# Kernel tuning notes

Measured on AMD Instinct MI355X. Metric: run time of the kernel, lower is better.

## Reference

```python
"""Interleaved hybrid decoder trunk: four pre-norm residual layers; layer i uses token mixer (i mod 4) and every layer ends with a gated ConvFFN.
Mixers: 0 multi-scale causal pooling (PoolFormer), 1 diagonal complex SSM (S5), 2 RG-LRU recurrent block (Hawk/Griffin), 3 stick-breaking attention with QK-norm.
Input x: (BATCH, SEQ, D_MODEL) float32. Output: (BATCH, SEQ, D_MODEL).
"""
import math
import jax, jax.numpy as jnp
from jax import lax

D_MODEL = 1024
BATCH = 16
SEQ = 2048
DEPTH = 4

N_MIXERS = 4
EPS = 1e-6
POOL_WINDOWS = (2, 4, 8, 16)
POOL_GROUP = D_MODEL // len(POOL_WINDOWS)
S5_GROUP = 16
S5_GROUPS = D_MODEL // S5_GROUP
S5_STATE = 64
S5_DT_MIN = 1e-3
S5_DT_MAX = 1e-1
LRU_WIDTH = D_MODEL
LRU_BLOCKS = 4
LRU_BLOCK = LRU_WIDTH // LRU_BLOCKS
LRU_CONV = 4
LRU_C = 8.0
SB_HEADS = 16
SB_HEAD_DIM = D_MODEL // SB_HEADS
SB_Q_BLOCK = 128
FFN_HIDDEN = 2816
FFN_CONV = 3


def n_layers_of(m):
    return len(range(m, DEPTH, N_MIXERS))


def rms_norm(x, g):
    xf = x.astype(jnp.float32)
    y = xf * lax.rsqrt(jnp.mean(xf * xf, axis=-1, keepdims=True) + EPS)
    return (y * g.astype(jnp.float32)).astype(x.dtype)


def causal_depthwise_conv(x, w, b):
    k_width = w.shape[0]
    seq = x.shape[1]
    xp = jnp.pad(x, ((0, 0), (k_width - 1, 0), (0, 0)))
    y = b
    for k in range(k_width):
        y = y + w[k] * xp[:, k:k + seq]
    return y


def linear_scan_combine(left, right):
    a_l, b_l = left
    a_r, b_r = right
    return a_r * a_l, a_r * b_l + b_r


def pool_mixer(x, w, b, scale):
    bsz, seq, _ = x.shape
    xf = x.astype(jnp.float32)
    cs = jnp.pad(jnp.cumsum(xf, axis=1), ((0, 0), (1, 0), (0, 0)))
    pos = jnp.arange(seq)
    groups = []
    for gi, w_len in enumerate(POOL_WINDOWS):
        c = cs[..., gi * POOL_GROUP:(gi + 1) * POOL_GROUP]
        lo = jnp.maximum(pos + 1 - w_len, 0)
        window_sum = c[:, 1:] - jnp.take(c, lo, axis=1)
        count = (pos + 1 - lo).astype(jnp.float32)[:, None]
        groups.append(window_sum / count - xf[..., gi * POOL_GROUP:(gi + 1) * POOL_GROUP])
    d = jnp.stack(groups, axis=2)
    y = jnp.einsum('bsgc,gcd->bsgd', d, w.astype(jnp.float32)).reshape(bsz, seq, D_MODEL) + b
    return (scale * y).astype(x.dtype)


def s5_mixer(x, lam_re, lam_im, log_dt, b_re, b_im, c_re, c_im, d_skip, w_out, b_out):
    f32 = jnp.float32
    bsz, seq, _ = x.shape
    xf = x.astype(f32)
    u = xf.reshape(bsz, seq, S5_GROUPS, S5_GROUP)
    lam = lax.complex(jnp.minimum(lam_re.astype(f32), -1e-4), lam_im.astype(f32))
    dt = jnp.exp(log_dt.astype(f32))[:, None]
    lam_bar = jnp.exp(lam * dt)
    b_bar = ((lam_bar - 1.0) / lam)[..., None] * lax.complex(b_re.astype(f32), b_im.astype(f32))
    bu = lax.complex(jnp.einsum('bsgh,gph->bsgp', u, jnp.real(b_bar)),
                     jnp.einsum('bsgh,gph->bsgp', u, jnp.imag(b_bar)))
    a = jnp.broadcast_to(lam_bar, (seq,) + lam_bar.shape)[None]
    _, states = lax.associative_scan(linear_scan_combine, (a, bu), axis=1)
    y = (jnp.einsum('bsgp,ghp->bsgh', jnp.real(states), c_re.astype(f32))
         - jnp.einsum('bsgp,ghp->bsgh', jnp.imag(states), c_im.astype(f32)))
    y = y.reshape(bsz, seq, D_MODEL) + d_skip.astype(f32) * xf
    y = jax.nn.gelu(y).astype(x.dtype)
    val, gate = jnp.split(y @ w_out + b_out, 2, axis=-1)
    return val * jax.nn.sigmoid(gate)


def rglru_mixer(x, w_in, conv_w, conv_b, w_a, b_a, w_x, b_x, lam, w_out):
    f32 = jnp.float32
    bsz, seq, _ = x.shape
    gate_branch, rec = jnp.split(x @ w_in, 2, axis=-1)
    rec = causal_depthwise_conv(rec, conv_w, conv_b).astype(f32)
    rb = rec.reshape(bsz, seq, LRU_BLOCKS, LRU_BLOCK)
    r = jax.nn.sigmoid(jnp.einsum('bsnc,ncd->bsnd', rb, w_a.astype(f32)).reshape(bsz, seq, LRU_WIDTH) + b_a)
    i = jax.nn.sigmoid(jnp.einsum('bsnc,ncd->bsnd', rb, w_x.astype(f32)).reshape(bsz, seq, LRU_WIDTH) + b_x)
    log_a = -LRU_C * r * jax.nn.softplus(-lam.astype(f32))
    a = jnp.exp(log_a)
    mult = jnp.sqrt(-jnp.expm1(2.0 * log_a))
    _, h = lax.associative_scan(linear_scan_combine, (a, mult * (i * rec)), axis=1)
    y = jax.nn.gelu(gate_branch.astype(f32)) * h
    return y.astype(x.dtype) @ w_out


def stick_breaking_mixer(x, w_qkv, q_g, k_g, w_o):
    bsz, seq, _ = x.shape
    q, k, v = jnp.split(x @ w_qkv, 3, axis=-1)
    to_heads = lambda t: t.reshape(bsz, seq, SB_HEADS, SB_HEAD_DIM).transpose(0, 2, 1, 3)
    q = rms_norm(to_heads(q), q_g)
    k = rms_norm(to_heads(k), k_g)
    v = to_heads(v)
    scale = 1.0 / math.sqrt(SB_HEAD_DIM)
    outs = []
    for start in range(0, seq, SB_Q_BLOCK):
        end = start + SB_Q_BLOCK
        kb, vb = k[:, :, :end], v[:, :, :end]
        z = jnp.einsum('bhtd,bhsd->bhts', q[:, :, start:end], kb).astype(jnp.float32) * scale
        t_pos = start + jnp.arange(SB_Q_BLOCK)[:, None]
        s_pos = jnp.arange(end)[None, :]
        mask = s_pos < t_pos
        log_1m_beta = jnp.where(mask, jax.nn.log_sigmoid(-z), 0.0)
        rest = lax.cumsum(log_1m_beta, axis=3, reverse=True) - log_1m_beta
        att = jnp.where(mask, jnp.exp(jax.nn.log_sigmoid(z) + rest), 0.0)
        outs.append(jnp.einsum('bhts,bhsd->bhtd', att.astype(v.dtype), vb))
    o = jnp.concatenate(outs, axis=2).transpose(0, 2, 1, 3).reshape(bsz, seq, D_MODEL)
    return o @ w_o


def conv_ffn(x, w_in, conv_w, conv_b, w_out):
    h = causal_depthwise_conv(x @ w_in, conv_w, conv_b)
    val, gate = jnp.split(h, 2, axis=-1)
    return (jax.nn.silu(gate) * val) @ w_out


def setup_inputs(seed: int = 0) -> dict:
    key = jax.random.key(seed)
    ks = iter(jax.random.split(key, 40))
    nrm = lambda shape, std: jax.random.normal(next(ks), shape, jnp.float32) * std
    gain = lambda shape: 1.0 + nrm(shape, 0.02)
    nA, nB, nC, nD = (n_layers_of(m) for m in range(N_MIXERS))
    G, P, H = S5_GROUPS, S5_STATE, S5_GROUP
    a0 = jax.random.uniform(next(ks), (nC, LRU_WIDTH), jnp.float32, 0.9, 0.999)
    return {
        "x": nrm((BATCH, SEQ, D_MODEL), 1.0),
        "norm_mix_g": gain((DEPTH, D_MODEL)),
        "norm_ffn_g": gain((DEPTH, D_MODEL)),
        "pool_w": nrm((nA, len(POOL_WINDOWS), POOL_GROUP, POOL_GROUP), POOL_GROUP ** -0.5),
        "pool_b": nrm((nA, D_MODEL), 0.01),
        "pool_scale": 1.0 + nrm((nA, D_MODEL), 0.1),
        "s5_lam_re": -0.5 + nrm((nA * 0 + nB, G, P), 0.01),
        "s5_lam_im": math.pi * jnp.arange(P, dtype=jnp.float32) + nrm((nB, G, P), 0.01),
        "s5_log_dt": jax.random.uniform(next(ks), (nB, G), jnp.float32, math.log(S5_DT_MIN), math.log(S5_DT_MAX)),
        "s5_b_re": nrm((nB, G, P, H), (2 * H) ** -0.5),
        "s5_b_im": nrm((nB, G, P, H), (2 * H) ** -0.5),
        "s5_c_re": nrm((nB, G, H, P), P ** -0.5),
        "s5_c_im": nrm((nB, G, H, P), P ** -0.5),
        "s5_d": nrm((nB, D_MODEL), 1.0),
        "s5_w_out": nrm((nB, D_MODEL, 2 * D_MODEL), D_MODEL ** -0.5),
        "s5_b_out": nrm((nB, 2 * D_MODEL), 0.01),
        "lru_w_in": nrm((nC, D_MODEL, 2 * LRU_WIDTH), D_MODEL ** -0.5),
        "lru_conv_w": nrm((nC, LRU_CONV, LRU_WIDTH), LRU_CONV ** -0.5),
        "lru_conv_b": nrm((nC, LRU_WIDTH), 0.01),
        "lru_w_a": nrm((nC, LRU_BLOCKS, LRU_BLOCK, LRU_BLOCK), LRU_BLOCK ** -0.5),
        "lru_b_a": nrm((nC, LRU_WIDTH), 0.01),
        "lru_w_x": nrm((nC, LRU_BLOCKS, LRU_BLOCK, LRU_BLOCK), LRU_BLOCK ** -0.5),
        "lru_b_x": nrm((nC, LRU_WIDTH), 0.01),
        "lru_lam": jnp.log(a0) - jnp.log1p(-a0),
        "lru_w_out": nrm((nC, LRU_WIDTH, D_MODEL), LRU_WIDTH ** -0.5),
        "sb_w_qkv": nrm((nD, D_MODEL, 3 * D_MODEL), D_MODEL ** -0.5),
        "sb_q_g": gain((nD, SB_HEAD_DIM)),
        "sb_k_g": gain((nD, SB_HEAD_DIM)),
        "sb_w_o": nrm((nD, D_MODEL, D_MODEL), D_MODEL ** -0.5),
        "ffn_w_in": nrm((DEPTH, D_MODEL, 2 * FFN_HIDDEN), D_MODEL ** -0.5),
        "ffn_conv_w": nrm((DEPTH, FFN_CONV, 2 * FFN_HIDDEN), FFN_CONV ** -0.5),
        "ffn_conv_b": nrm((DEPTH, 2 * FFN_HIDDEN), 0.01),
        "ffn_w_out": nrm((DEPTH, FFN_HIDDEN, D_MODEL), FFN_HIDDEN ** -0.5),
    }


def reference(x, norm_mix_g, norm_ffn_g,
              pool_w, pool_b, pool_scale,
              s5_lam_re, s5_lam_im, s5_log_dt, s5_b_re, s5_b_im, s5_c_re, s5_c_im, s5_d, s5_w_out, s5_b_out,
              lru_w_in, lru_conv_w, lru_conv_b, lru_w_a, lru_b_a, lru_w_x, lru_b_x, lru_lam, lru_w_out,
              sb_w_qkv, sb_q_g, sb_k_g, sb_w_o,
              ffn_w_in, ffn_conv_w, ffn_conv_b, ffn_w_out):
    for layer in range(DEPTH):
        m, j = layer % N_MIXERS, layer // N_MIXERS
        h = rms_norm(x, norm_mix_g[layer])
        if m == 0:
            y = pool_mixer(h, pool_w[j], pool_b[j], pool_scale[j])
        elif m == 1:
            y = s5_mixer(h, s5_lam_re[j], s5_lam_im[j], s5_log_dt[j], s5_b_re[j], s5_b_im[j],
                         s5_c_re[j], s5_c_im[j], s5_d[j], s5_w_out[j], s5_b_out[j])
        elif m == 2:
            y = rglru_mixer(h, lru_w_in[j], lru_conv_w[j], lru_conv_b[j], lru_w_a[j], lru_b_a[j],
                            lru_w_x[j], lru_b_x[j], lru_lam[j], lru_w_out[j])
        else:
            y = stick_breaking_mixer(h, sb_w_qkv[j], sb_q_g[j], sb_k_g[j], sb_w_o[j])
        x = x + y.astype(x.dtype)
        f = conv_ffn(rms_norm(x, norm_ffn_g[layer]), ffn_w_in[layer], ffn_conv_w[layer], ffn_conv_b[layer], ffn_w_out[layer])
        x = x + f.astype(x.dtype)
    return x
```

## Files before the change

### kernel.hip

```cpp
#include <hip/hip_runtime.h>
#include <hip/hip_cooperative_groups.h>
#include <cstdio>
#include <cstring>
namespace cg = cooperative_groups;

#define LAS __attribute__((address_space(3)))
typedef unsigned short bf16_t;
typedef short bf16x8 __attribute__((ext_vector_type(8)));
typedef short bf16x4 __attribute__((ext_vector_type(4)));
typedef float f32x4 __attribute__((ext_vector_type(4)));
typedef float f32x16 __attribute__((ext_vector_type(16)));
typedef unsigned u32x4 __attribute__((ext_vector_type(4)));
typedef unsigned u32x2 __attribute__((ext_vector_type(2)));

constexpr int T = 32768, D = 1024, SEQ = 2048, FH = 2816, F2 = 5632;
constexpr int NTHREADS = 512;
constexpr int LDS_BYTES = 147456;
constexpr int XCH_OFF = 131072, MISC_OFF = 131072 + 8192;
constexpr size_t MiB = 1u << 20;
constexpr size_t WS_WPOOL = 1 * MiB, WS_WS5 = 2 * MiB, WS_WLIN = 6 * MiB, WS_WGATE = 10 * MiB, WS_WLOUT = 11 * MiB,
                 WS_WQKV = 13 * MiB, WS_WWO = 19 * MiB, WS_WF1 = 21 * MiB, WS_WF2 = 65 * MiB,
                 WS_HN = 96 * MiB, WS_BIG = 160 * MiB, WS_RAW = 480 * MiB, WS_END = 492 * MiB;
constexpr size_t ACT = 64 * MiB;

// ... 106 lines not shown
            PG8_WAIT_L(8); PG8_BAR; PG8_WAIT_L(0); PG8_MMA(0, 0, At, B0); PG8_BAR; PG8_SCHED;
            PG8_LDB(B1, 1, 1); PG8_STAGE(PG8_SB(1, 0), b3, voffB);
            PG8_BAR; PG8_WAIT_L(0); PG8_MMA(0, 1, At, B1); PG8_BAR;
            PG8_LDA(At, 1, 1); PG8_STAGE(PG8_SA(1, 0), a3, voffA);
            PG8_BAR; PG8_WAIT_L(0); PG8_MMA(1, 0, At, B0); PG8_BAR; PG8_SCHED;
            PG8_STAGE(PG8_SB(1, 1), b3 + hstepB, voffB);
            PG8_WAIT_V(6); PG8_BAR; PG8_MMA(1, 1, At, B1); PG8_BAR;
        }
        E(acc, cur, wr, wc, fr, fq);
        if (!has_next) break;
#pragma unroll
        for (int a = 0; a < 2; ++a)
#pragma unroll
            for (int b = 0; b < 2; ++b)
#pragma unroll
                for (int m = 0; m < 4; ++m)
#pragma unroll
                    for (int n = 0; n < 2; ++n) acc[a][b][m][n] = (f32x4){0.f, 0.f, 0.f, 0.f};
        cur = nxt; cA = nA; cB = nB; ++ui;
    }
    PG8_WAIT_V(0);
    if (wr == 0) PG8_BAR;
    PG8_BAR;
#undef PG8_SA
#undef PG8_SB
#undef PG8_STAGE
#undef PG8_LDA
#undef PG8_LDB
#undef PG8_MMA
#undef PG8_WAIT_V
#undef PG8_WAIT_L
#undef PG8_BAR
#undef PG8_SCHED
}
}
using pg8::Unit;
typedef const f32x4 (&AccRef)[2][2][4][2];

struct EpiRes {
    static constexpr bool PERM = false;
    const float* base; float* out; const float* scale; const float* bias;
    __device__ __forceinline__ void operator()(AccRef acc, const Unit& u, int wr, int wc, int fr, int fq) const {
        const int row0 = u.pm * 256 + wr * 64 + fr, col0 = u.pn * 256 + wc * 32 + 4 * fq;
        f32x4 sv[2][2], bv[2][2];
#pragma unroll
        for (int bj = 0; bj < 2; ++bj)
#pragma unroll
            for (int n = 0; n < 2; ++n) {
                sv[bj][n] = scale ? *(const f32x4*)(scale + col0 + bj * 128 + n * 16) : (f32x4){1.f, 1.f, 1.f, 1.f};
                bv[bj][n] = bias ? *(const f32x4*)(bias + col0 + bj * 128 + n * 16) : (f32x4){0.f, 0.f, 0.f, 0.f}; }
#pragma unroll
        for (int ai = 0; ai < 2; ++ai)
#pragma unroll
            for (int m = 0; m < 4; ++m) { const size_t off = (size_t)(row0 + ai * 128 + m * 16) * D + col0;
#pragma unroll
                for (int bj = 0; bj < 2; ++bj)
#pragma unroll
                    for (int n = 0; n < 2; ++n) { const f32x4 b = *(const f32x4*)(base + off + bj * 128 + n * 16);
                        *(f32x4*)(out + off + bj * 128 + n * 16) = b + sv[bj][n] * (acc[ai][bj][m][n] + bv[bj][n]); }
                asm volatile("" ::: "memory"); }
    }
};
struct EpiGateRes {
    static constexpr bool PERM = true;
    float* x; const float* bias;
    __device__ __forceinline__ void operator()(AccRef acc, const Unit& u, int wr, int wc, int fr, int fq) const {
        const int row0 = u.pm * 256 + wr * 64 + fr, col0 = u.pn * 128 + wc * 32 + 8 * fq;
        f32x4 bv[2], bg[2];
#pragma unroll
        for (int n = 0; n < 2; ++n) { bv[n] = *(const f32x4*)(bias + col0 + 4 * n); bg[n] = *(const f32x4*)(bias + D + col0 + 4 * n); }
#pragma unroll
        for (int ai = 0; ai < 2; ++ai)
#pragma unroll
            for (int m = 0; m < 4; ++m) { float* xp = x + (size_t)(row0 + ai * 128 + m * 16) * D + col0;
#pragma unroll
                for (int n = 0; n < 2; ++n) { f32x4 xv = *(const f32x4*)(xp + 4 * n); const f32x4 v = acc[ai][0][m][n] + bv[n], gt = acc[ai][1][m][n] + bg[n];
#pragma unroll
                    for (int j = 0; j < 4; ++j) xv[j] += v[j] * sigmoidf_(gt[j]);
                    *(f32x4*)(xp + 4 * n) = xv; }
                asm volatile("" ::: "memory"); }
    }
};
struct EpiLruIn {
    static constexpr bool PERM = true;
    bf16_t* GG; bf16_t* RP;
    __device__ __forceinline__ void operator()(AccRef acc, const Unit& u, int wr, int wc, int fr, int fq) const {
        const int row0 = u.pm * 256 + wr * 64 + fr; const bool isg = u.pn < 4;
        bf16_t* dst = isg ? GG : RP; const int col0 = (u.pn & 3) * 256 + wc * 32 + 8 * fq;
#pragma unroll
        for (int ai = 0; ai < 2; ++ai)
#pragma unroll
            for (int m = 0; m < 4; ++m) { bf16_t* rp = dst + (size_t)(row0 + ai * 128 + m * 16) * D + col0;
#pragma unroll
                for (int bj = 0; bj < 2; ++bj) { f32x4 v0 = acc[ai][bj][m][0], v1 = acc[ai][bj][m][1];
                    if (isg) {
#pragma unroll
                        for (int j = 0; j < 4; ++j) { v0[j] = gelu_tanh(v0[j]); v1[j] = gelu_tanh(v1[j]); } }
                    u32x4 w; w.x = cvt_pk_bf16(v0[0], v0[1]); w.y = cvt_pk_bf16(v0[2], v0[3]); w.z = cvt_pk_bf16(v1[0], v1[1]); w.w = cvt_pk_bf16(v1[2], v1[3]);
                    *(u32x4*)(rp + bj * 128) = w; } }
    }
};
struct EpiGates {
    static constexpr bool PERM = true;
    const bf16_t* REC; bf16_t* LA; bf16_t* BV; const float* b_a; const float* b_x; const float* lam;
    __device__ __forceinline__ void operator()(AccRef acc, const Unit& u, int wr, int wc, int fr, int fq) const {
        const int row0 = u.pm * 256 + wr * 64 + fr, col0 = u.pn * 128 + wc * 32 + 8 * fq;
#pragma unroll
        for (int n = 0; n < 2; ++n) {
            const f32x4 ba = *(const f32x4*)(b_a + col0 + 4 * n), bx = *(const f32x4*)(b_x + col0 + 4 * n), l = *(const f32x4*)(lam + col0 + 4 * n);
            f32x4 k8;
#pragma unroll
            for (int j = 0; j < 4; ++j) k8[j] = -8.0f * __logf(1.0f + __expf(-l[j]));
#pragma unroll
            for (int ai = 0; ai < 2; ++ai)
#pragma unroll
                for (int m = 0; m < 4; ++m) { const size_t off = (size_t)(row0 + ai * 128 + m * 16) * D + col0 + 4 * n;
                    const u32x2 rw = *(const u32x2*)(REC + off); float lo[4], bo[4];
#pragma unroll
                    for (int j = 0; j < 4; ++j) { const unsigned w = rw[j >> 1]; const float rec = (j & 1) ? bfhi(w) : bflo(w);
                        const float r = sigmoidf_(acc[ai][0][m][n][j] + ba[j]), ig = sigmoidf_(acc[ai][1][m][n][j] + bx[j]);
                        const float la = k8[j] * r; const float mult = __builtin_sqrtf(1.0f - __expf(2.0f * la));
                        lo[j] = la; bo[j] = mult * ig * rec; }
                    *(u32x2*)(LA + off) = (u32x2){cvt_pk_bf16(lo[0], lo[1]), cvt_pk_bf16(lo[2], lo[3])}; *(u32x2*)(BV + off) = (u32x2){cvt_pk_bf16(bo[0], bo[1]), cvt_pk_bf16(bo[2], bo[3])};
                    asm volatile("" ::: "memory"); }
        }
    }
};
struct EpiQKV {
    static constexpr bool PERM = true;
    bf16_t* QKV; const float* qg; const float* kg;
    __device__ __forceinline__ void operator()(AccRef acc, const Unit& u, int wr, int wc, int fr, int fq) const {
        const int which = u.pn >> 2, row0 = u.pm * 256 + wr * 64 + fr, col0 = (u.pn & 3) * 256 + wc * 64 + 8 * fq;
        bf16_t* dst = QKV + (size_t)which * ((size_t)T * D);
        f32x4 gv[2][2];
#pragma unroll
        for (int bj = 0; bj < 2; ++bj)
#pragma unroll
            for (int n = 0; n < 2; ++n) { const f32x4 a = *(const f32x4*)(qg + 32 * bj + 8 * fq + 4 * n), b = *(const f32x4*)(kg + 32 * bj + 8 * fq + 4 * n);
                gv[bj][n] = which == 0 ? a : (which == 1 ? b : (f32x4){1.f, 1.f, 1.f, 1.f}); }
#pragma unroll
        for (int ai = 0; ai < 2; ++ai)
#pragma unroll
            for (int m = 0; m < 4; ++m) {
                float sc = 1.0f;
                if (which < 2) { float ss = 0.f;
#pragma unroll
                    for (int bj = 0; bj < 2; ++bj)
#pragma unroll
                        for (int n = 0; n < 2; ++n) { const f32x4 v = acc[ai][bj][m][n]; ss += (v[0] * v[0] + v[1] * v[1]) + (v[2] * v[2] + v[3] * v[3]); }
                    ss += __shfl_xor(ss, 16); ss += __shfl_xor(ss, 32);
                    sc = rsqrtf(ss * (1.0f / 64.0f) + 1e-6f) * (which == 0 ? 0.125f : 1.0f); }
                bf16_t* rp = dst + (size_t)(row0 + ai * 128 + m * 16) * D + col0;
#pragma unroll
                for (int bj = 0; bj < 2; ++bj) { const f32x4 v0 = acc[ai][bj][m][0] * gv[bj][0] * sc, v1 = acc[ai][bj][m][1] * gv[bj][1] * sc;
                    u32x4 w; w.x = cvt_pk_bf16(v0[0], v0[1]); w.y = cvt_pk_bf16(v0[2], v0[3]); w.z = cvt_pk_bf16(v1[0], v1[1]); w.w = cvt_pk_bf16(v1[2], v1[3]);
                    *(u32x4*)(rp + bj * 32) = w; } }
    }
};
struct EpiFfn1 {
    static constexpr bool PERM = true;
    bf16_t* Aout; const float* cw; const float* cb; float* raw; LAS float* xch;
    __device__ __forceinline__ void operator()(AccRef acc, const Unit& u, int wr, int wc, int fr, int fq) const {
        const int clb = 32 * wc + 8 * fq;
        if (fr >= 14) {
#pragma unroll
            for (int ai = 0; ai < 2; ++ai)
#pragma unroll
                for (int bj = 0; bj < 2; ++bj)
#pragma unroll
                    for (int n = 0; n < 2; ++n) *(LAS f32x4*)(xch + ((ai * 2 + wr) * 2 + (fr - 14)) * 256 + bj * 128 + clb + 4 * n) = acc[ai][bj][3][n];
        }
        float* rawu = raw + (size_t)(u.pm * 22 + u.pn) * 1024;
        if (wr == 0 && fr < 2) {
#pragma unroll
            for (int bj = 0; bj < 2; ++bj)
#pragma unroll
                for (int n = 0; n < 2; ++n) *(f32x4*)(rawu + fr * 256 + bj * 128 + clb + 4 * n) = acc[0][bj][0][n];
        }
        if (wr == 1 && fr >= 14) {
#pragma unroll
            for (int bj = 0; bj < 2; ++bj)
#pragma unroll
                for (int n = 0; n < 2; ++n) *(f32x4*)(rawu + (fr - 12) * 256 + bj * 128 + clb + 4 * n) = acc[1][bj][3][n];
        }
        asm volatile("s_waitcnt lgkmcnt(0)" ::: "memory"); __builtin_amdgcn_s_barrier(); __builtin_amdgcn_s_barrier(); asm volatile("" ::: "memory");
        const int hc0 = 128 * u.pn + clb, row0 = u.pm * 256 + wr * 64 + fr;
        const float m1 = fr == 0 ? 1.f : 0.f, m2 = fr < 2 ? 1.f : 0.f;
#pragma unroll
        for (int n = 0; n < 2; ++n) {
            const float* cv = cw + hc0 + 4 * n; const float* cg = cw + FH + hc0 + 4 * n;
            const f32x4 w0v = *(const f32x4*)(cv), w1v = *(const f32x4*)(cv + F2), w2v = *(const f32x4*)(cv + 2 * F2), bvv = *(const f32x4*)(cb + hc0 + 4 * n);
            const f32x4 w0g = *(const f32x4*)(cg), w1g = *(const f32x4*)(cg + F2), w2g = *(const f32x4*)(cg + 2 * F2), bvg = *(const f32x4*)(cb + FH + hc0 + 4 * n);
            const f32x4 w0vm = w0v * m2, w1vm = w1v * m1, w0gm = w0g * m2, w1gm = w1g * m1;
#pragma unroll
            for (int ai = 0; ai < 2; ++ai) {
                f32x4 hv = (f32x4){0.f, 0.f, 0.f, 0.f}, hg = hv;
                const int pb = ai * 2 + wr - 1;
                if (pb >= 0 && fr >= 14) { hv = *(const LAS f32x4*)(xch + (pb * 2 + (fr - 14)) * 256 + clb + 4 * n); hg = *(const LAS f32x4*)(xch + (pb * 2 + (fr - 14)) * 256 + 128 + clb + 4 * n); }
#pragma unroll
                for (int m = 0; m < 4; ++m) {
                    const f32x4 pv = m ? acc[ai][0][m ? m - 1 : 0][n] : hv, pg = m ? acc[ai][1][m ? m - 1 : 0][n] : hg;
                    const f32x4 cvv = acc[ai][0][m][n], cgg = acc[ai][1][m][n];
                    float o[4];
#pragma unroll
                    for (int j = 0; j < 4; ++j) {
                        float hval = bvv[j] + w2v[j] * cvv[j];
                        conv_taps(hval, cvv[j], pv[j], w1v[j], w0v[j], w1vm[j], w0vm[j]);
                        float hgat = bvg[j] + w2g[j] * cgg[j];
                        conv_taps(hgat, cgg[j], pg[j], w1g[j], w0g[j], w1gm[j], w0gm[j]);
                        o[j] = hgat * sigmoidf_(hgat) * hval; }
                    u32x2 w; w.x = cvt_pk_bf16(o[0], o[1]); w.y = cvt_pk_bf16(o[2], o[3]);
                    *(u32x2*)(Aout + (size_t)(row0 + ai * 128 + m * 16) * FH + hc0 + 4 * n) = w; } } }
    }
};

#define XB_TMO      128
#define XB_XCNT(j)  (256  + 64 * (j))
#define XB_XSUB(j)  (1280 + 64 * (j))
#define XB_XGEN(j)  (2304 + 64 * (j))
#define XB_TOP      3328
#define XB_TOPGEN   3392
#define XCD_BAR_WORDS 3456
#define XB_SPIN_CAP (1u << 24)
__device__ __forceinline__ unsigned xb_ld(unsigned* p)              { return __hip_atomic_load(p, __ATOMIC_RELAXED, __HIP_MEMORY_SCOPE_AGENT); }
__device__ __forceinline__ unsigned xb_add(unsigned* p, unsigned v) { return __hip_atomic_fetch_add(p, v, __ATOMIC_RELAXED, __HIP_MEMORY_SCOPE_AGENT); }
__device__ __forceinline__ unsigned xb_xcc_id() { return (unsigned)__builtin_amdgcn_s_getreg((3 << 11) | 20) & 0xFu; }
#define XB_SPIN(cond, bar) do { unsigned _sp = 0; while (cond) { __builtin_amdgcn_s_sleep(1); \
    if ((++_sp & 255u) == 0u) { if (xb_ld(&(bar)[XB_TMO])) break; if (_sp > XB_SPIN_CAP) { atomicAdd(&(bar)[XB_TMO], 1u); break; } } } } while (0)
struct XcdBarrier { unsigned* bar; unsigned x; volatile LAS unsigned* st; };
__device__ __forceinline__ XcdBarrier xcd_barrier_post(unsigned* bar, volatile LAS unsigned* st) {
    XcdBarrier b; b.bar = bar; b.x = xb_xcc_id(); b.st = st;
    if (threadIdx.x == 0) (void)xb_add(&bar[XB_XCNT(b.x)], 1u);
    return b;
}
__device__ __forceinline__ void xcd_barrier_complete(unsigned* bar, unsigned x, unsigned& nloc, unsigned& nx) {
    const unsigned G = gridDim.x * gridDim.y * gridDim.z;
    unsigned sum, cnt, mine, sp = 0u;
    for (;;) {
        sum = 0u; cnt = 0u; mine = 0u;
#pragma unroll
        for (unsigned j = 0; j < 16; ++j) { const unsigned c = xb_ld(&bar[XB_XCNT(j)]); sum += c; cnt += (c > 0u) ? 1u : 0u; mine = (j == x) ? c : mine; }
        if (sum == G) break;
        __builtin_amdgcn_s_sleep(1);
        if ((++sp & 255u) == 0u) { if (xb_ld(&bar[XB_TMO])) break; if (sp > XB_SPIN_CAP) { atomicAdd(&bar[XB_TMO], 1u); break; } }
    }
    nloc = mine > 0u ? mine : 1u; nx = cnt > 0u ? cnt : 1u;
}
__device__ __forceinline__ void xcd_barrier(const XcdBarrier& b) {
// ... 15 lines not shown
            else XB_SPIN(xb_ld(&bar[XB_TOPGEN]) == tg, bar);
            __builtin_amdgcn_fence(__ATOMIC_ACQUIRE, "agent");
            xb_add(&bar[XB_XGEN(b.x)], 1u);
            asm volatile("s_waitcnt vmcnt(0)" ::: "memory");
        } else {
            XB_SPIN(xb_ld(&bar[XB_XGEN(b.x)]) == gen, bar);
            __builtin_amdgcn_fence(__ATOMIC_ACQUIRE, "agent");
            asm volatile("s_waitcnt vmcnt(0)" ::: "memory");
        }
    }
    __syncthreads();
}

struct Job { const float* src; bf16_t* dst; int K, ld, nrows, map, hh, item0; };
constexpr int NJOBS = 33;
struct Params {
    const float* in[33]; float* out; unsigned char* ws;
    Job jobs[NJOBS]; int nitems; int pad;
};

__device__ __forceinline__ int map_col(int map, int hh, int j) {
    if (map == 0) return j;
    if (map == 1) { const int pn = j >> 8, bj = (j >> 7) & 1, i = j & 127; return bj * hh + 128 * pn + i; }
    const int pn = j >> 8, cl = j & 255, bj = cl >> 7, h4 = (cl & 127) >> 5, i = cl & 31; return 256 * pn + 64 * h4 + 32 * bj + i;
}

__device__ __forceinline__ void weights_phase(const Params& P, LAS unsigned char* lds) {
    const int tid__ = otid(); const int lane = tid__ & 63, wave = tid__ >> 6;
    LAS float* scr = (LAS float*)(lds + wave * 8448);
    const int gw = blockIdx.x * 8 + wave, ngw = gridDim.x * 8;
    for (int it = gw; it < P.nitems; it += ngw) {
        int ji = 0;
#pragma unroll 1
        for (int q = 1; q < NJOBS; ++q) if (it >= P.jobs[q].item0) ji = q;
        const Job jb = P.jobs[ji];
        const int r = it - jb.item0, nblk = jb.nrows / 32, kb = r / nblk, nb = r % nblk, k0 = 64 * kb, n0 = 32 * nb, c0 = map_col(jb.map, jb.hh, n0);
#pragma unroll 8
        for (int i = 0; i < 32; ++i) { const int kk = 2 * i + (lane >> 5); scr[kk * 33 + (lane & 31)] = jb.src[(size_t)(k0 + kk) * jb.ld + c0 + (lane & 31)]; }
        asm volatile("s_waitcnt lgkmcnt(0)" ::: "memory");
        const int c = lane & 7;
#pragma unroll
        for (int j = 0; j < 4; ++j) { const int n = (lane >> 3) + 8 * j; const LAS float* s = scr + (8 * c) * 33 + n;
            u32x4 o; o.x = cvt_pk_bf16(s[0 * 33], s[1 * 33]); o.y = cvt_pk_bf16(s[2 * 33], s[3 * 33]); o.z = cvt_pk_bf16(s[4 * 33], s[5 * 33]); o.w = cvt_pk_bf16(s[6 * 33], s[7 * 33]);
            *(u32x4*)(jb.dst + (size_t)(n0 + n) * jb.K + k0 + 8 * c) = o; }
        asm volatile("s_waitcnt lgkmcnt(0)" ::: "memory");
    }
}
__device__ __forceinline__ void rmsnorm_phase(const float* x, const float* g, bf16_t* hn) {
    const int tid__ = otid(); const int lane = tid__ & 63, wave = tid__ >> 6;
    const int gw = blockIdx.x * 8 + wave, ngw = gridDim.x * 8;
    f32x4 gv[4];
#pragma unroll
    for (int j = 0; j < 4; ++j) gv[j] = *((const f32x4*)g + lane + 64 * j);
    for (int m = gw; m < T; m += ngw) {
        const f32x4* xr = (const f32x4*)(x + (size_t)m * D) + lane;
        f32x4 v[4]; float s = 0.f;
#pragma unroll
        for (int j = 0; j < 4; ++j) { v[j] = xr[64 * j]; s += (v[j][0] * v[j][0] + v[j][1] * v[j][1]) + (v[j][2] * v[j][2] + v[j][3] * v[j][3]); }
        const float rstd = rsqrtf(wave_sum(s) * (1.0f / D) + 1e-6f);
        u32x2* o = (u32x2*)(hn + (size_t)m * D) + lane;
#pragma unroll
        for (int j = 0; j < 4; ++j) { const f32x4 y = v[j] * rstd * gv[j]; u32x2 w; w.x = cvt_pk_bf16(y[0], y[1]); w.y = cvt_pk_bf16(y[2], y[3]); o[64 * j] = w; }
    }
}
__device__ __forceinline__ void ld8(const bf16_t* p, float (&v)[8]) {
    const u32x4 w = *(const u32x4*)p;
#pragma unroll
    for (int i = 0; i < 4; ++i) { v[2 * i] = bflo(w[i]); v[2 * i + 1] = bfhi(w[i]); }
}
__device__ __forceinline__ void st8(bf16_t* p, const float (&v)[8]) {
    u32x4 w; w.x = cvt_pk_bf16(v[0], v[1]); w.y = cvt_pk_bf16(v[2], v[3]); w.z = cvt_pk_bf16(v[4], v[5]); w.w = cvt_pk_bf16(v[6], v[7]);
    *(u32x4*)p = w;
}
__device__ __forceinline__ void pool_phase(const bf16_t* hn, bf16_t* dd) {
    for (int gid = blockIdx.x * NTHREADS + otid(); gid < (T / 32) * 128; gid += gridDim.x * NTHREADS) {
        const int col8 = gid & 127, chunk = gid >> 7, w = 2 << (col8 >> 5), t0 = chunk * 32, pos0 = t0 & (SEQ - 1);
        const bf16_t* hp = hn + (size_t)t0 * D + col8 * 8; bf16_t* dp = dd + (size_t)t0 * D + col8 * 8;
        float s[8];
#pragma unroll
        for (int i = 0; i < 8; ++i) s[i] = 0.f;
        if (pos0) for (int k = 1; k <= w; ++k) { float v[8]; ld8(hp - (size_t)k * D, v);
#pragma unroll
            for (int i = 0; i < 8; ++i) s[i] += v[i]; }
        for (int i = 0; i < 32; ++i) {
            float cur[8]; ld8(hp + (size_t)i * D, cur); const int pos = pos0 + i;
#pragma unroll
            for (int q = 0; q < 8; ++q) s[q] += cur[q];
            if (pos >= w) { float v[8]; ld8(hp + (size_t)(i - w) * D, v);
#pragma unroll
                for (int q = 0; q < 8; ++q) s[q] -= v[q]; }
            const float inv = 1.0f / (float)(pos + 1 < w ? pos + 1 : w);
            float o[8];
#pragma unroll
            for (int q = 0; q < 8; ++q) o[q] = s[q] * inv - cur[q];
            st8(dp + (size_t)i * D, o);
        }
    }
}
__device__ __forceinline__ void lruconv_phase(const bf16_t* pre, const float* cw, const float* cb, bf16_t* rec) {
    for (int gid = blockIdx.x * NTHREADS + otid(); gid < (T / 32) * 128; gid += gridDim.x * NTHREADS) {
        const int col8 = gid & 127, chunk = gid >> 7, t0 = chunk * 32, pos0 = t0 & (SEQ - 1);
        const bf16_t* hp = pre + (size_t)t0 * D + col8 * 8; bf16_t* dp = rec + (size_t)t0 * D + col8 * 8;
        float w0[8], w1[8], w2[8], w3[8], bb[8], p3[8], p2[8], p1[8];
#pragma unroll
        for (int i = 0; i < 8; ++i) { w0[i] = cw[col8 * 8 + i]; w1[i] = cw[D + col8 * 8 + i]; w2[i] = cw[2 * D + col8 * 8 + i]; w3[i] = cw[3 * D + col8 * 8 + i]; bb[i] = cb[col8 * 8 + i]; p3[i] = 0.f; p2[i] = 0.f; p1[i] = 0.f; }
        if (pos0) { ld8(hp - 3 * (size_t)D, p3); ld8(hp - 2 * (size_t)D, p2); ld8(hp - (size_t)D, p1); }
        for (int i = 0; i < 32; ++i) {
            float cur[8], o[8]; ld8(hp + (size_t)i * D, cur);
#pragma unroll
            for (int q = 0; q < 8; ++q) { o[q] = bb[q] + w0[q] * p3[q] + w1[q] * p2[q] + w2[q] * p1[q] + w3[q] * cur[q]; p3[q] = p2[q]; p2[q] = p1[q]; p1[q] = cur[q]; }
            st8(dp + (size_t)i * D, o);
        }
    }
}
__device__ __forceinline__ void lruscan_phase(const bf16_t* LA, const bf16_t* BV, bf16_t* GG, LAS unsigned char* lds) {
// ... 46 lines not shown
    for (int it = gw; it < 16 * 16 * 32; it += ngw) {
        const int st = it & 31, h = (it >> 5) & 15, b = it >> 9, s0 = st * 64;
#pragma unroll
        for (int j = 0; j < 8; ++j) { const int i = (lane >> 3) + 8 * j, c = lane & 7;
            const u32x4 w = *(const u32x4*)(V + (size_t)(b * SEQ + s0 + i) * D + h * 64 + 8 * c);
            *(LAS u32x2*)(scr + i * 68 + 8 * c) = (u32x2){w.x, w.y}; *(LAS u32x2*)(scr + i * 68 + 8 * c + 4) = (u32x2){w.z, w.w}; }
        asm volatile("s_waitcnt lgkmcnt(0)" ::: "memory");
#pragma unroll
        for (int j = 0; j < 8; ++j) { const int d = (lane >> 3) + 8 * j, c = lane & 7;
            unsigned short e[8];
#pragma unroll
            for (int k = 0; k < 8; ++k) e[k] = scr[(8 * c + k) * 68 + d];
            u32x4 w; w.x = e[0] | ((unsigned)e[1] << 16); w.y = e[2] | ((unsigned)e[3] << 16); w.z = e[4] | ((unsigned)e[5] << 16); w.w = e[6] | ((unsigned)e[7] << 16);
            *(u32x4*)(VT + ((size_t)(b * 16 + h) * 64 + d) * SEQ + s0 + 8 * c) = w; }
        asm volatile("s_waitcnt lgkmcnt(0)" ::: "memory");
    }
}

__device__ __forceinline__ void s5_phase(const Params& P, const bf16_t* hn, bf16_t* ys, LAS unsigned char* lds) {
    const int tid__ = otid(); const int lane = tid__ & 63, wave = tid__ >> 6;
    if (wave >= 4) return;
    LAS unsigned* S = (LAS unsigned*)(lds + wave * 8704);
    const float* lam_re = P.in[6]; const float* lam_im = P.in[7]; const float* log_dt = P.in[8]; const float* b_re = P.in[9]; const float* b_im = P.in[10];
    const float* c_re = P.in[11]; const float* c_im = P.in[12]; const float* dsk = P.in[13];
    const int c32 = lane & 31, hf = lane >> 5, c16 = lane & 15, q4 = lane >> 4;
    for (int unit = blockIdx.x * 4 + wave; unit < 1024; unit += gridDim.x * 4) {
        const int b = unit >> 6, g = unit & 63;
        const float dt = expf(log_dt[g]);
        float ar, ai;
        { const float lr = fminf(lam_re[g * 64 + lane], -1e-4f), li = lam_im[g * 64 + lane]; const float er = expf(lr * dt); ar = er * cosf(li * dt); ai = er * sinf(li * dt); }
        bf16x8 Bre[2], Bim[2];
#pragma unroll
        for (int pb = 0; pb < 2; ++pb) {
            const int pp = pb * 32 + c32;
            const float lr = fminf(lam_re[g * 64 + pp], -1e-4f), li = lam_im[g * 64 + pp]; const float er = expf(lr * dt);
            const float nr = er * cosf(li * dt) - 1.0f, ni = er * sinf(li * dt), dd = lr * lr + li * li;
            const float cr = (nr * lr + ni * li) / dd, ci = (ni * lr - nr * li) / dd;
            const float* br = b_re + (size_t)(g * 64 + pp) * 16 + 8 * hf; const float* bi = b_im + (size_t)(g * 64 + pp) * 16 + 8 * hf;
            unsigned wr_[4], wi_[4];
#pragma unroll
            for (int i = 0; i < 4; ++i) { const float r0 = br[2 * i], i0 = bi[2 * i], r1 = br[2 * i + 1], i1 = bi[2 * i + 1];
                wr_[i] = cvt_pk_bf16(cr * r0 - ci * i0, cr * r1 - ci * i1); wi_[i] = cvt_pk_bf16(cr * i0 + ci * r0, cr * i1 + ci * r1); }
            Bre[pb] = __builtin_bit_cast(bf16x8, (u32x4){wr_[0], wr_[1], wr_[2], wr_[3]}); Bim[pb] = __builtin_bit_cast(bf16x8, (u32x4){wi_[0], wi_[1], wi_[2], wi_[3]});
        }
        bf16x8 Cf[4];
#pragma unroll
        for (int kb = 0; kb < 4; ++kb) { const int p0 = kb * 16 + 4 * q4; const float* cr = c_re + (size_t)(g * 16 + c16) * 64 + p0; const float* ci = c_im + (size_t)(g * 16 + c16) * 64 + p0;
            Cf[kb] = __builtin_bit_cast(bf16x8, (u32x4){cvt_pk_bf16(cr[0], -ci[0]), cvt_pk_bf16(cr[1], -ci[1]), cvt_pk_bf16(cr[2], -ci[2]), cvt_pk_bf16(cr[3], -ci[3])}); }
        float dk[4];
#pragma unroll
        for (int r = 0; r < 4; ++r) dk[r] = dsk[g * 16 + 4 * q4 + r];
        float sr = 0.f, si = 0.f;
        const bf16_t* hb = hn + (size_t)b * SEQ * D + g * 16; bf16_t* yb = ys + (size_t)b * SEQ * D + g * 16;
        for (int c = 0; c < SEQ / 32; ++c) {
            const int t0 = c * 32;
            const bf16x8 uf = *(const bf16x8*)(hb + (size_t)(t0 + c32) * D + 8 * hf);
            const f32x16 z16 = {0.f, 0.f, 0.f, 0.f, 0.f, 0.f, 0.f, 0.f, 0.f, 0.f, 0.f, 0.f, 0.f, 0.f, 0.f, 0.f};
            f32x16 r0 = __builtin_amdgcn_mfma_f32_32x32x16_bf16(uf, Bre[0], z16, 0, 0, 0), r1 = __builtin_amdgcn_mfma_f32_32x32x16_bf16(uf, Bre[1], z16, 0, 0, 0);
            f32x16 i0 = __builtin_amdgcn_mfma_f32_32x32x16_bf16(uf, Bim[0], z16, 0, 0, 0), i1 = __builtin_amdgcn_mfma_f32_32x32x16_bf16(uf, Bim[1], z16, 0, 0, 0);
#pragma unroll
            for (int q = 0; q < 4; ++q) {
                float xr[8], xi[8];
#pragma unroll
                for (int i = 0; i < 4; ++i) {
                    auto pr = __builtin_amdgcn_permlane32_swap(__float_as_uint(r0[4 * q + i]), __float_as_uint(r1[4 * q + i]), false, false);
                    auto pi = __builtin_amdgcn_permlane32_swap(__float_as_uint(i0[4 * q + i]), __float_as_uint(i1[4 * q + i]), false, false);
                    xr[i] = __uint_as_float(pr[0]); xr[4 + i] = __uint_as_float(pr[1]); xi[i] = __uint_as_float(pi[0]); xi[4 + i] = __uint_as_float(pi[1]); }
#pragma unroll
                for (int i = 0; i < 8; ++i) { const float nr = ar * sr - ai * si + xr[i], ni = ar * si + ai * sr + xi[i]; sr = nr; si = ni;
                    S[(8 * q + i) * 68 + lane] = cvt_pk_bf16(sr, si); }
            }
            asm volatile("" ::: "memory");
#pragma unroll
            for (int tb = 0; tb < 2; ++tb) {
                f32x4 y = (f32x4){0.f, 0.f, 0.f, 0.f};
#pragma unroll
                for (int kb = 0; kb < 4; ++kb) { const bf16x8 sf = __builtin_bit_cast(bf16x8, *(const LAS u32x4*)(S + (tb * 16 + c16) * 68 + kb * 16 + 4 * q4));
                    y = __builtin_amdgcn_mfma_f32_16x16x32_bf16(Cf[kb], sf, y, 0, 0, 0); }
                const size_t off = (size_t)(t0 + tb * 16 + c16) * D + 4 * q4;
                const u32x2 uw = *(const u32x2*)(hb + off);
                const float u0 = bflo(uw.x), u1 = bfhi(uw.x), u2 = bflo(uw.y), u3 = bfhi(uw.y);
                u32x2 w; w.x = cvt_pk_bf16(gelu_tanh(y[0] + dk[0] * u0), gelu_tanh(y[1] + dk[1] * u1)); w.y = cvt_pk_bf16(gelu_tanh(y[2] + dk[2] * u2), gelu_tanh(y[3] + dk[3] * u3));
                *(u32x2*)(yb + off) = w;
            }
        }
    }
}

__device__ __forceinline__ void attn_phase(const bf16_t* Q, const bf16_t* Kb, const bf16_t* VT, bf16_t* O) {
    const int tid__ = otid(); const int lane = tid__ & 63, wave = tid__ >> 6, c32 = lane & 31, hf = lane >> 5;
    for (int bh = blockIdx.x; bh < 256; bh += gridDim.x) {
        const int b = bh >> 4, h = bh & 15;
        const bf16_t* vtb = VT + (size_t)(b * 16 + h) * 64 * SEQ;
        for (int it = 0; it < 8; ++it) {
            const int qb = wave * 8 + it, t0 = qb * 32;
            const bf16_t* qp = Q + (size_t)(b * SEQ + t0 + c32) * D + h * 64 + 8 * hf;
            bf16x8 qf[4];
#pragma unroll
            for (int kd = 0; kd < 4; ++kd) qf[kd] = *(const bf16x8*)(qp + 16 * kd);
            f32x16 o0 = {0.f, 0.f, 0.f, 0.f, 0.f, 0.f, 0.f, 0.f, 0.f, 0.f, 0.f, 0.f, 0.f, 0.f, 0.f, 0.f}, o1 = o0;
            float R = 0.f;
            for (int kt = qb; kt >= 0; --kt) {
                const int s0 = kt * 32;
                const bf16_t* kp = Kb + (size_t)(b * SEQ + s0 + c32) * D + h * 64 + 8 * hf;
                f32x16 z = {0.f, 0.f, 0.f, 0.f, 0.f, 0.f, 0.f, 0.f, 0.f, 0.f, 0.f, 0.f, 0.f, 0.f, 0.f, 0.f};
#pragma unroll
                for (int kd = 0; kd < 4; ++kd) { const bf16x8 kf = *(const bf16x8*)(kp + 16 * kd); z = __builtin_amdgcn_mfma_f32_32x32x16_bf16(kf, qf[kd], z, 0, 0, 0); }
                bf16x8 vf[2][2];
#pragma unroll
                for (int db = 0; db < 2; ++db)
#pragma unroll
                    for (int ks = 0; ks < 2; ++ks) { const bf16_t* vp = vtb + (size_t)(db * 32 + c32) * SEQ + s0 + 16 * ks + 4 * hf;
                        const u32x2 a = *(const u32x2*)vp, c = *(const u32x2*)(vp + 8); vf[db][ks] = __builtin_bit_cast(bf16x8, (u32x4){a.x, a.y, c.x, c.y}); }
                float L[16], lg[16];
                const bool diag = (kt == qb);
#pragma unroll
                for (int r = 0; r < 16; ++r) { const float zz = z[r]; const float sp = fmaxf(zz, 0.f) + __logf(1.0f + __expf(-fabsf(zz)));
                    const int sl = 8 * (r >> 2) + 4 * hf + (r & 3); const bool valid = !diag || (sl < c32);
                    L[r] = valid ? -sp : 0.f; lg[r] = valid ? zz - sp : -1e30f; }
                float bs[4], pbs[4];
#pragma unroll
                for (int q = 0; q < 4; ++q) { bs[q] = (L[4 * q] + L[4 * q + 1]) + (L[4 * q + 2] + L[4 * q + 3]); pbs[q] = __shfl_xor(bs[q], 32); }
                float after = R; float att[16];
#pragma unroll
                for (int q = 3; q >= 0; --q) {
                    const float off = after + (hf == 0 ? pbs[q] : 0.f);
                    const float e3 = off, e2 = e3 + L[4 * q + 3], e1 = e2 + L[4 * q + 2], e0 = e1 + L[4 * q + 1];
                    att[4 * q + 3] = __expf(lg[4 * q + 3] + e3); att[4 * q + 2] = __expf(lg[4 * q + 2] + e2); att[4 * q + 1] = __expf(lg[4 * q + 1] + e1); att[4 * q] = __expf(lg[4 * q] + e0);
                    after += bs[q] + pbs[q];
                }
                R = after;
#pragma unroll
                for (int ks = 0; ks < 2; ++ks) {
                    const bf16x8 pf = __builtin_bit_cast(bf16x8, (u32x4){cvt_pk_bf16(att[8 * ks], att[8 * ks + 1]), cvt_pk_bf16(att[8 * ks + 2], att[8 * ks + 3]), cvt_pk_bf16(att[8 * ks + 4], att[8 * ks + 5]), cvt_pk_bf16(att[8 * ks + 6], att[8 * ks + 7])});
                    o0 = __builtin_amdgcn_mfma_f32_32x32x16_bf16(vf[0][ks], pf, o0, 0, 0, 0); o1 = __builtin_amdgcn_mfma_f32_32x32x16_bf16(vf[1][ks], pf, o1, 0, 0, 0); }
                if (__all(R < -120.0f)) break;
            }
            bf16_t* op = O + (size_t)(b * SEQ + t0 + c32) * D + h * 64 + 4 * hf;
#pragma unroll
            for (int q = 0; q < 4; ++q) {
                u32x2 w0; w0.x = cvt_pk_bf16(o0[4 * q], o0[4 * q + 1]); w0.y = cvt_pk_bf16(o0[4 * q + 2], o0[4 * q + 3]); *(u32x2*)(op + 8 * q) = w0;
                u32x2 w1; w1.x = cvt_pk_bf16(o1[4 * q], o1[4 * q + 1]); w1.y = cvt_pk_bf16(o1[4 * q + 2], o1[4 * q + 3]); *(u32x2*)(op + 32 + 8 * q) = w1; }
        }
    }
}


__global__ void __launch_bounds__(NTHREADS, 2) fwd_megakernel(Params P) {
    extern __shared__ __attribute__((aligned(16))) unsigned char lds_raw[];
    LAS unsigned char* lds = (LAS unsigned char*)lds_raw;
    cg::grid_group grid = cg::this_grid();
    unsigned char* ws = P.ws;
    bf16_t* HN = (bf16_t*)(ws + WS_HN);
    bf16_t* B0 = (bf16_t*)(ws + WS_BIG); bf16_t* B1 = (bf16_t*)(ws + WS_BIG + ACT); bf16_t* B2 = (bf16_t*)(ws + WS_BIG + 2 * ACT); bf16_t* B3 = (bf16_t*)(ws + WS_BIG + 3 * ACT); bf16_t* B4 = (bf16_t*)(ws + WS_BIG + 4 * ACT);
    float* RAW = (float*)(ws + WS_RAW);
    float* X = P.out;
    const int G = gridDim.x, bx = blockIdx.x;
    pg8::StaticOrder S;
    volatile LAS unsigned* MISC = (volatile LAS unsigned*)(lds + MISC_OFF);
    if (threadIdx.x < 2) MISC[threadIdx.x] = 0u;
// ... 104 lines not shown
```

Measured before the change: 4.212 ms.

## Batch global loads in GEMM epilogues and software-prefetch next tiles in loops

Several GEMM epilogues (residual add, gated residual, LRU gates, FFN conv) now issue all their global loads into registers before computing, so memory latency overlaps instead of serialising per row. The rmsnorm row loop, the S5 chunk scan and the stick-breaking attention K loop each prefetch the next iteration's operands into registers one step ahead. The cost is higher register pressure, which could lower occupancy or cause spills in the persistent 512-thread kernel.

```diff
diff --git a/kernel.hip b/kernel.hip
--- a/kernel.hip
+++ b/kernel.hip
@@ -182,12 +182,20 @@
 #pragma unroll
         for (int ai = 0; ai < 2; ++ai)
 #pragma unroll
-            for (int m = 0; m < 4; ++m) { const size_t off = (size_t)(row0 + ai * 128 + m * 16) * D + col0;
-#pragma unroll
-                for (int bj = 0; bj < 2; ++bj)
-#pragma unroll
-                    for (int n = 0; n < 2; ++n) { const f32x4 b = *(const f32x4*)(base + off + bj * 128 + n * 16);
-                        *(f32x4*)(out + off + bj * 128 + n * 16) = b + sv[bj][n] * (acc[ai][bj][m][n] + bv[bj][n]); }
+            for (int mh = 0; mh < 2; ++mh) {
+                f32x4 bs[2][2][2];
+#pragma unroll
+                for (int m = 0; m < 2; ++m)
+#pragma unroll
+                    for (int bj = 0; bj < 2; ++bj)
+#pragma unroll
+                        for (int n = 0; n < 2; ++n) bs[m][bj][n] = *(const f32x4*)(base + (size_t)(row0 + ai * 128 + (2 * mh + m) * 16) * D + col0 + bj * 128 + n * 16);
+#pragma unroll
+                for (int m = 0; m < 2; ++m)
+#pragma unroll
+                    for (int bj = 0; bj < 2; ++bj)
+#pragma unroll
+                        for (int n = 0; n < 2; ++n) *(f32x4*)(out + (size_t)(row0 + ai * 128 + (2 * mh + m) * 16) * D + col0 + bj * 128 + n * 16) = bs[m][bj][n] + sv[bj][n] * (acc[ai][bj][2 * mh + m][n] + bv[bj][n]);
                 asm volatile("" ::: "memory"); }
     }
 };
@@ -200,15 +208,20 @@
 #pragma unroll
         for (int n = 0; n < 2; ++n) { bv[n] = *(const f32x4*)(bias + col0 + 4 * n); bg[n] = *(const f32x4*)(bias + D + col0 + 4 * n); }
 #pragma unroll
-        for (int ai = 0; ai < 2; ++ai)
-#pragma unroll
-            for (int m = 0; m < 4; ++m) { float* xp = x + (size_t)(row0 + ai * 128 + m * 16) * D + col0;
-#pragma unroll
-                for (int n = 0; n < 2; ++n) { f32x4 xv = *(const f32x4*)(xp + 4 * n); const f32x4 v = acc[ai][0][m][n] + bv[n], gt = acc[ai][1][m][n] + bg[n];
+        for (int ai = 0; ai < 2; ++ai) {
+            f32x4 xs[4][2];
+#pragma unroll
+            for (int m = 0; m < 4; ++m)
+#pragma unroll
+                for (int n = 0; n < 2; ++n) xs[m][n] = *(const f32x4*)(x + (size_t)(row0 + ai * 128 + m * 16) * D + col0 + 4 * n);
+#pragma unroll
+            for (int m = 0; m < 4; ++m)
+#pragma unroll
+                for (int n = 0; n < 2; ++n) { f32x4 xv = xs[m][n]; const f32x4 v = acc[ai][0][m][n] + bv[n], gt = acc[ai][1][m][n] + bg[n];
 #pragma unroll
                     for (int j = 0; j < 4; ++j) xv[j] += v[j] * sigmoidf_(gt[j]);
-                    *(f32x4*)(xp + 4 * n) = xv; }
-                asm volatile("" ::: "memory"); }
+                    *(f32x4*)(x + (size_t)(row0 + ai * 128 + m * 16) * D + col0 + 4 * n) = xv; }
+            asm volatile("" ::: "memory"); }
     }
 };
 struct EpiLruIn {
@@ -235,6 +248,11 @@
     const bf16_t* REC; bf16_t* LA; bf16_t* BV; const float* b_a; const float* b_x; const float* lam;
     __device__ __forceinline__ void operator()(AccRef acc, const Unit& u, int wr, int wc, int fr, int fq) const {
         const int row0 = u.pm * 256 + wr * 64 + fr, col0 = u.pn * 128 + wc * 32 + 8 * fq;
+        u32x4 rws[2][4];
+#pragma unroll
+        for (int ai = 0; ai < 2; ++ai)
+#pragma unroll
+            for (int m = 0; m < 4; ++m) rws[ai][m] = *(const u32x4*)(REC + (size_t)(row0 + ai * 128 + m * 16) * D + col0);
 #pragma unroll
         for (int n = 0; n < 2; ++n) {
             const f32x4 ba = *(const f32x4*)(b_a + col0 + 4 * n), bx = *(const f32x4*)(b_x + col0 + 4 * n), l = *(const f32x4*)(lam + col0 + 4 * n);
@@ -245,14 +263,13 @@
             for (int ai = 0; ai < 2; ++ai)
 #pragma unroll
                 for (int m = 0; m < 4; ++m) { const size_t off = (size_t)(row0 + ai * 128 + m * 16) * D + col0 + 4 * n;
-                    const u32x2 rw = *(const u32x2*)(REC + off); float lo[4], bo[4];
-#pragma unroll
-                    for (int j = 0; j < 4; ++j) { const unsigned w = rw[j >> 1]; const float rec = (j & 1) ? bfhi(w) : bflo(w);
+                    float lo[4], bo[4];
+#pragma unroll
+                    for (int j = 0; j < 4; ++j) { const unsigned w = rws[ai][m][2 * n + (j >> 1)]; const float rec = (j & 1) ? bfhi(w) : bflo(w);
                         const float r = sigmoidf_(acc[ai][0][m][n][j] + ba[j]), ig = sigmoidf_(acc[ai][1][m][n][j] + bx[j]);
                         const float la = k8[j] * r; const float mult = __builtin_sqrtf(1.0f - __expf(2.0f * la));
                         lo[j] = la; bo[j] = mult * ig * rec; }
-                    *(u32x2*)(LA + off) = (u32x2){cvt_pk_bf16(lo[0], lo[1]), cvt_pk_bf16(lo[2], lo[3])}; *(u32x2*)(BV + off) = (u32x2){cvt_pk_bf16(bo[0], bo[1]), cvt_pk_bf16(bo[2], bo[3])};
-                    asm volatile("" ::: "memory"); }
+                    *(u32x2*)(LA + off) = (u32x2){cvt_pk_bf16(lo[0], lo[1]), cvt_pk_bf16(lo[2], lo[3])}; *(u32x2*)(BV + off) = (u32x2){cvt_pk_bf16(bo[0], bo[1]), cvt_pk_bf16(bo[2], bo[3])}; }
         }
     }
 };
@@ -292,6 +309,10 @@
     bf16_t* Aout; const float* cw; const float* cb; float* raw; LAS float* xch;
     __device__ __forceinline__ void operator()(AccRef acc, const Unit& u, int wr, int wc, int fr, int fq) const {
         const int clb = 32 * wc + 8 * fq;
+        f32x4 cwv[2][8];
+        { const float* cv = cw + 128 * u.pn + clb; const float* cg = cv + FH; const float* bp = cb + 128 * u.pn + clb;
+          cwv[0][0] = *(const f32x4*)(cv); cwv[0][1] = *(const f32x4*)(cv + F2); cwv[0][2] = *(const f32x4*)(cv + 2 * F2); cwv[0][3] = *(const f32x4*)(bp);
+          cwv[0][4] = *(const f32x4*)(cg); cwv[0][5] = *(const f32x4*)(cg + F2); cwv[0][6] = *(const f32x4*)(cg + 2 * F2); cwv[0][7] = *(const f32x4*)(bp + FH); }
         if (fr >= 14) {
 #pragma unroll
             for (int ai = 0; ai < 2; ++ai)
@@ -318,12 +339,16 @@
         const float m1 = fr == 0 ? 1.f : 0.f, m2 = fr < 2 ? 1.f : 0.f;
 #pragma unroll
         for (int n = 0; n < 2; ++n) {
-            const float* cv = cw + hc0 + 4 * n; const float* cg = cw + FH + hc0 + 4 * n;
-            const f32x4 w0v = *(const f32x4*)(cv), w1v = *(const f32x4*)(cv + F2), w2v = *(const f32x4*)(cv + 2 * F2), bvv = *(const f32x4*)(cb + hc0 + 4 * n);
-            const f32x4 w0g = *(const f32x4*)(cg), w1g = *(const f32x4*)(cg + F2), w2g = *(const f32x4*)(cg + 2 * F2), bvg = *(const f32x4*)(cb + FH + hc0 + 4 * n);
+            const f32x4 w0v = cwv[n][0], w1v = cwv[n][1], w2v = cwv[n][2], bvv = cwv[n][3], w0g = cwv[n][4], w1g = cwv[n][5], w2g = cwv[n][6], bvg = cwv[n][7];
             const f32x4 w0vm = w0v * m2, w1vm = w1v * m1, w0gm = w0g * m2, w1gm = w1g * m1;
 #pragma unroll
             for (int ai = 0; ai < 2; ++ai) {
+                if (n == 0 && ai == 1) {
+                    asm volatile("" ::: "memory");
+                    const float* cv = cw + hc0 + 4; const float* cg = cv + FH; const float* bp = cb + hc0 + 4;
+                    cwv[1][0] = *(const f32x4*)(cv); cwv[1][1] = *(const f32x4*)(cv + F2); cwv[1][2] = *(const f32x4*)(cv + 2 * F2); cwv[1][3] = *(const f32x4*)(bp);
+                    cwv[1][4] = *(const f32x4*)(cg); cwv[1][5] = *(const f32x4*)(cg + F2); cwv[1][6] = *(const f32x4*)(cg + 2 * F2); cwv[1][7] = *(const f32x4*)(bp + FH);
+                    asm volatile("" ::: "memory"); }
                 f32x4 hv = (f32x4){0.f, 0.f, 0.f, 0.f}, hg = hv;
                 const int pb = ai * 2 + wr - 1;
                 if (pb >= 0 && fr >= 14) { hv = *(const LAS f32x4*)(xch + (pb * 2 + (fr - 14)) * 256 + clb + 4 * n); hg = *(const LAS f32x4*)(xch + (pb * 2 + (fr - 14)) * 256 + 128 + clb + 4 * n); }
@@ -445,15 +470,24 @@
     f32x4 gv[4];
 #pragma unroll
     for (int j = 0; j < 4; ++j) gv[j] = *((const f32x4*)g + lane + 64 * j);
+    f32x4 v[4];
+    if (gw < T) {
+#pragma unroll
+        for (int j = 0; j < 4; ++j) v[j] = ((const f32x4*)(x + (size_t)gw * D) + lane)[64 * j]; }
     for (int m = gw; m < T; m += ngw) {
-        const f32x4* xr = (const f32x4*)(x + (size_t)m * D) + lane;
-        f32x4 v[4]; float s = 0.f;
-#pragma unroll
-        for (int j = 0; j < 4; ++j) { v[j] = xr[64 * j]; s += (v[j][0] * v[j][0] + v[j][1] * v[j][1]) + (v[j][2] * v[j][2] + v[j][3] * v[j][3]); }
+        f32x4 vn[4];
+        const int mn = (m + ngw < T) ? m + ngw : m;
+#pragma unroll
+        for (int j = 0; j < 4; ++j) vn[j] = ((const f32x4*)(x + (size_t)mn * D) + lane)[64 * j];
+        float s = 0.f;
+#pragma unroll
+        for (int j = 0; j < 4; ++j) s += (v[j][0] * v[j][0] + v[j][1] * v[j][1]) + (v[j][2] * v[j][2] + v[j][3] * v[j][3]);
         const float rstd = rsqrtf(wave_sum(s) * (1.0f / D) + 1e-6f);
         u32x2* o = (u32x2*)(hn + (size_t)m * D) + lane;
 #pragma unroll
         for (int j = 0; j < 4; ++j) { const f32x4 y = v[j] * rstd * gv[j]; u32x2 w; w.x = cvt_pk_bf16(y[0], y[1]); w.y = cvt_pk_bf16(y[2], y[3]); o[64 * j] = w; }
+#pragma unroll
+        for (int j = 0; j < 4; ++j) v[j] = vn[j];
     }
 }
 __device__ __forceinline__ void ld8(const bf16_t* p, float (&v)[8]) {
@@ -606,9 +640,17 @@
         for (int r = 0; r < 4; ++r) dk[r] = dsk[g * 16 + 4 * q4 + r];
         float sr = 0.f, si = 0.f;
         const bf16_t* hb = hn + (size_t)b * SEQ * D + g * 16; bf16_t* yb = ys + (size_t)b * SEQ * D + g * 16;
+        bf16x8 ufn = *(const bf16x8*)(hb + (size_t)c32 * D + 8 * hf);
+        u32x2 uwn[2];
+#pragma unroll
+        for (int tb = 0; tb < 2; ++tb) uwn[tb] = *(const u32x2*)(hb + (size_t)(tb * 16 + c16) * D + 4 * q4);
         for (int c = 0; c < SEQ / 32; ++c) {
             const int t0 = c * 32;
-            const bf16x8 uf = *(const bf16x8*)(hb + (size_t)(t0 + c32) * D + 8 * hf);
+            const bf16x8 uf = ufn; const u32x2 uwc[2] = {uwn[0], uwn[1]};
+            { const int tn = (c + 1 < SEQ / 32) ? t0 + 32 : t0;
+              ufn = *(const bf16x8*)(hb + (size_t)(tn + c32) * D + 8 * hf);
+#pragma unroll
+              for (int tb = 0; tb < 2; ++tb) uwn[tb] = *(const u32x2*)(hb + (size_t)(tn + tb * 16 + c16) * D + 4 * q4); }
             const f32x16 z16 = {0.f, 0.f, 0.f, 0.f, 0.f, 0.f, 0.f, 0.f, 0.f, 0.f, 0.f, 0.f, 0.f, 0.f, 0.f, 0.f};
             f32x16 r0 = __builtin_amdgcn_mfma_f32_32x32x16_bf16(uf, Bre[0], z16, 0, 0, 0), r1 = __builtin_amdgcn_mfma_f32_32x32x16_bf16(uf, Bre[1], z16, 0, 0, 0);
             f32x16 i0 = __builtin_amdgcn_mfma_f32_32x32x16_bf16(uf, Bim[0], z16, 0, 0, 0), i1 = __builtin_amdgcn_mfma_f32_32x32x16_bf16(uf, Bim[1], z16, 0, 0, 0);
@@ -632,7 +674,7 @@
                 for (int kb = 0; kb < 4; ++kb) { const bf16x8 sf = __builtin_bit_cast(bf16x8, *(const LAS u32x4*)(S + (tb * 16 + c16) * 68 + kb * 16 + 4 * q4));
                     y = __builtin_amdgcn_mfma_f32_16x16x32_bf16(Cf[kb], sf, y, 0, 0, 0); }
                 const size_t off = (size_t)(t0 + tb * 16 + c16) * D + 4 * q4;
-                const u32x2 uw = *(const u32x2*)(hb + off);
+                const u32x2 uw = uwc[tb];
                 const float u0 = bflo(uw.x), u1 = bfhi(uw.x), u2 = bflo(uw.y), u3 = bfhi(uw.y);
                 u32x2 w; w.x = cvt_pk_bf16(gelu_tanh(y[0] + dk[0] * u0), gelu_tanh(y[1] + dk[1] * u1)); w.y = cvt_pk_bf16(gelu_tanh(y[2] + dk[2] * u2), gelu_tanh(y[3] + dk[3] * u3));
                 *(u32x2*)(yb + off) = w;
@@ -654,12 +696,19 @@
             for (int kd = 0; kd < 4; ++kd) qf[kd] = *(const bf16x8*)(qp + 16 * kd);
             f32x16 o0 = {0.f, 0.f, 0.f, 0.f, 0.f, 0.f, 0.f, 0.f, 0.f, 0.f, 0.f, 0.f, 0.f, 0.f, 0.f, 0.f}, o1 = o0;
             float R = 0.f;
+            bf16x8 kfn[4];
+            { const bf16_t* kp = Kb + (size_t)(b * SEQ + qb * 32 + c32) * D + h * 64 + 8 * hf;
+#pragma unroll
+              for (int kd = 0; kd < 4; ++kd) kfn[kd] = *(const bf16x8*)(kp + 16 * kd); }
             for (int kt = qb; kt >= 0; --kt) {
                 const int s0 = kt * 32;
-                const bf16_t* kp = Kb + (size_t)(b * SEQ + s0 + c32) * D + h * 64 + 8 * hf;
                 f32x16 z = {0.f, 0.f, 0.f, 0.f, 0.f, 0.f, 0.f, 0.f, 0.f, 0.f, 0.f, 0.f, 0.f, 0.f, 0.f, 0.f};
 #pragma unroll
-                for (int kd = 0; kd < 4; ++kd) { const bf16x8 kf = *(const bf16x8*)(kp + 16 * kd); z = __builtin_amdgcn_mfma_f32_32x32x16_bf16(kf, qf[kd], z, 0, 0, 0); }
+                for (int kd = 0; kd < 4; ++kd) z = __builtin_amdgcn_mfma_f32_32x32x16_bf16(kfn[kd], qf[kd], z, 0, 0, 0);
+                { const int sn = kt > 0 ? s0 - 32 : s0;
+                  const bf16_t* kp = Kb + (size_t)(b * SEQ + sn + c32) * D + h * 64 + 8 * hf;
+#pragma unroll
+                  for (int kd = 0; kd < 4; ++kd) kfn[kd] = *(const bf16x8*)(kp + 16 * kd); }
                 bf16x8 vf[2][2];
 #pragma unroll
                 for (int db = 0; db < 2; ++db)
```

Measured after the change: 4.165 ms. No clear change (-1.1%).
